# Kernel optimization log

Hardware: AMD Instinct MI355X
Metric: run time of the kernel (lower is better)

## Reference

```python
"""Hybrid bidirectional encoder trunk (DEPTH layers, one final RMSNorm).

Per layer:
  x += 0.5 * SwiGLU(RMSNorm(x))                                 macaron FFN, first half
  h  = RMSNorm(x); u = h @ W_in   single combined projection, columns split among
                                  conv-module GLU input, windowed-GQA q/k/v,
                                  neighbourhood-attention q/k/v, three branch gates
  yA = Conformer conv module (GLU -> depthwise conv31 -> LayerNorm -> swish -> pointwise)
  yB = banded windowed GQA (+-128 tokens, per-head sink logit, shared T5 bias) @ W_B
  yC = 2-D neighbourhood attention on the GRID_W-wide token grid (2-D rel. bias) @ W_C
  x += (sig(gA)*yA + sig(gB)*yB + sig(gC)*yC) @ W_out
  x += CrossAttn(RMSNorm(x), RMSNorm(mem))                      4 heads into 256 memory tokens
  x += 0.5 * SwiGLU(RMSNorm(x))                                 macaron FFN, second half

Inputs: x (BATCH, SEQ, D_MODEL), mem (BATCH, MEM_LEN, D_MODEL), per-layer weights stacked on a
leading DEPTH axis, one T5 bucket table (T5_BUCKETS, WIN_HEADS) shared by all layers.
Output: (BATCH, SEQ, D_MODEL).
"""
import jax
import jax.numpy as jnp
from jax import lax
import numpy as np

D_MODEL = 1024
BATCH = 8
SEQ = 4096
DEPTH = 2

MEM_LEN = 256
GRID_W = 64
EPS = 1e-6
NEG_INF = -1e30
HEAD_DIM = 64
D_FF = 11 * D_MODEL // 4
CONV_CH = D_MODEL // 4
CONV_WIDTH = 31
WIN_HEADS = (D_MODEL // 2) // HEAD_DIM
WIN_KV_HEADS = 2
WIN_GROUP = WIN_HEADS // WIN_KV_HEADS
WINDOW = 128
BLOCK = 128
T5_BUCKETS = 32
T5_MAX_DIST = 128
NA_HEADS = (D_MODEL // 4) // HEAD_DIM
NA_ROWS_MAX = 8
NA_COLS = 16
X_HEADS = 4
X_HEAD_DIM = D_MODEL // X_HEADS
N_BRANCH = 3
IN_WIDTHS = (2 * CONV_CH,
             WIN_HEADS * HEAD_DIM, WIN_KV_HEADS * HEAD_DIM, WIN_KV_HEADS * HEAD_DIM,
             NA_HEADS * HEAD_DIM, NA_HEADS * HEAD_DIM, NA_HEADS * HEAD_DIM,
             N_BRANCH * D_MODEL)
IN_WIDTH = sum(IN_WIDTHS)
IN_SPLITS = tuple(sum(IN_WIDTHS[:i + 1]) for i in range(len(IN_WIDTHS) - 1))


def rms_norm(x, g):
    xf = x.astype(jnp.float32)
    y = xf * lax.rsqrt(jnp.mean(xf * xf, axis=-1, keepdims=True) + EPS)
    return (y * g.astype(jnp.float32)).astype(x.dtype)


def layer_norm(x, g, b):
    xf = x.astype(jnp.float32)
    mu = jnp.mean(xf, axis=-1, keepdims=True)
    var = jnp.mean(jnp.square(xf - mu), axis=-1, keepdims=True)
    y = (xf - mu) * lax.rsqrt(var + EPS)
    return (y * g.astype(jnp.float32) + b.astype(jnp.float32)).astype(x.dtype)


def swiglu(x, w_gate, w_up, w_down):
    return (jax.nn.silu(x @ w_gate) * (x @ w_up)) @ w_down


def conformer_conv(u, dw_w, dw_b, ln_g, ln_b):
    a, gate = jnp.split(u, 2, axis=-1)
    z = a * jax.nn.sigmoid(gate)
    z = lax.conv_general_dilated(
        z, dw_w[:, None, :].astype(z.dtype), window_strides=(1,),
        padding=((CONV_WIDTH // 2, CONV_WIDTH // 2),),
        dimension_numbers=('NWC', 'WIO', 'NWC'),
        feature_group_count=CONV_CH) + dw_b
    z = layer_norm(z, ln_g, ln_b)
    return jax.nn.silu(z)


def t5_buckets(rel):
    half = T5_BUCKETS // 2
    max_exact = half // 2
    ret = (rel > 0).astype(np.int32) * half
    n = np.abs(rel)
    large = max_exact + (np.log(np.maximum(n, 1) / max_exact)
                         / np.log(T5_MAX_DIST / max_exact) * (half - max_exact)).astype(np.int32)
    large = np.minimum(large, half - 1)
    return ret + np.where(n < max_exact, n, large)


def windowed_gqa(q, k, v, sink, t5_table):
    bsz, seq = q.shape[0], q.shape[1]
    nblk = seq // BLOCK
    span = BLOCK + 2 * WINDOW
    rel = np.arange(span)[None, :] - WINDOW - np.arange(BLOCK)[:, None]
    band = np.abs(rel) <= WINDOW
    bias = jnp.transpose(t5_table[t5_buckets(rel)], (2, 0, 1)).astype(jnp.float32)
    bias = bias.reshape(WIN_KV_HEADS, WIN_GROUP, BLOCK, span)
    sink_g = sink.astype(jnp.float32).reshape(WIN_KV_HEADS, WIN_GROUP)[:, :, None, None]
    kp = jnp.pad(k, ((0, 0), (WINDOW, WINDOW), (0, 0), (0, 0)))
    vp = jnp.pad(v, ((0, 0), (WINDOW, WINDOW), (0, 0), (0, 0)))
    scale = HEAD_DIM ** -0.5

    def one_block(i):
        start = i * BLOCK
        qb = lax.dynamic_slice_in_dim(q, start, BLOCK, axis=1)
        kb = lax.dynamic_slice_in_dim(kp, start, span, axis=1)
        vb = lax.dynamic_slice_in_dim(vp, start, span, axis=1)
        s = jnp.einsum('bqkgd,bskd->bkgqs', qb, kb).astype(jnp.float32) * scale + bias
        kpos = start - WINDOW + jnp.arange(span)
        valid = jnp.logical_and(band, ((kpos >= 0) & (kpos < seq))[None, :])
        s = jnp.where(valid, s, NEG_INF)
        m = jnp.maximum(jnp.max(s, axis=-1, keepdims=True), sink_g)
        p = jnp.exp(s - m)
        p = p / (jnp.sum(p, axis=-1, keepdims=True) + jnp.exp(sink_g - m))
        o = jnp.einsum('bkgqs,bskd->bqkgd', p.astype(vb.dtype), vb)
        return o.reshape(bsz, BLOCK, WIN_HEADS * HEAD_DIM)

    out = lax.map(one_block, jnp.arange(nblk))
    return jnp.transpose(out, (1, 0, 2, 3)).reshape(bsz, seq, WIN_HEADS * HEAD_DIM)


def neighbourhood_attn(q, k, v, rpb):
    bsz, seq = q.shape[0], q.shape[1]
    rows = seq // GRID_W
    wr = min(NA_ROWS_MAX, rows)
    qg = q.reshape(bsz, rows, GRID_W, NA_HEADS, HEAD_DIM)
    kg = k.reshape(bsz, rows, GRID_W, NA_HEADS, HEAD_DIM)
    vg = v.reshape(bsz, rows, GRID_W, NA_HEADS, HEAD_DIM)
    col = np.arange(GRID_W)
    col_start = np.clip(col - NA_COLS // 2, 0, GRID_W - NA_COLS)
    col_idx = col_start[:, None] + np.arange(NA_COLS)[None, :]
    dcol = col_idx - col[:, None]
    rpb_c = rpb[:, :, dcol + NA_COLS - 1].astype(jnp.float32)
    scale = HEAD_DIM ** -0.5

    def one_row(r):
        rs = jnp.clip(r - wr // 2, 0, rows - wr)
        qr = lax.dynamic_index_in_dim(qg, r, axis=1, keepdims=False)
        kr = lax.dynamic_slice_in_dim(kg, rs, wr, axis=1)
        vr = lax.dynamic_slice_in_dim(vg, rs, wr, axis=1)
        kn = kr[:, :, col_idx]
        vn = vr[:, :, col_idx]
        drow = rs + jnp.arange(wr) - r
        bias = jnp.transpose(rpb_c[:, drow + NA_ROWS_MAX - 1], (0, 2, 1, 3))
        s = jnp.einsum('bchd,bwcjhd->bhcwj', qr, kn).astype(jnp.float32) * scale + bias
        p = jax.nn.softmax(s.reshape(bsz, NA_HEADS, GRID_W, wr * NA_COLS), axis=-1)
        p = p.reshape(bsz, NA_HEADS, GRID_W, wr, NA_COLS)
        o = jnp.einsum('bhcwj,bwcjhd->bchd', p.astype(vn.dtype), vn)
        return o.reshape(bsz, GRID_W, NA_HEADS * HEAD_DIM)

    out = lax.map(one_row, jnp.arange(rows))
    return jnp.transpose(out, (1, 0, 2, 3)).reshape(bsz, seq, NA_HEADS * HEAD_DIM)


def memory_cross_attn(h, mem_n, w_q, w_kv, w_o):
    bsz, seq = h.shape[0], h.shape[1]
    q = (h @ w_q).reshape(bsz, seq, X_HEADS, X_HEAD_DIM)
    k, v = jnp.split(mem_n @ w_kv, 2, axis=-1)
    k = k.reshape(bsz, -1, X_HEADS, X_HEAD_DIM)
    v = v.reshape(bsz, -1, X_HEADS, X_HEAD_DIM)
    s = jnp.einsum('bqhd,bmhd->bhqm', q, k).astype(jnp.float32) * (X_HEAD_DIM ** -0.5)
    p = jax.nn.softmax(s, axis=-1)
    o = jnp.einsum('bhqm,bmhd->bqhd', p.astype(v.dtype), v)
    return o.reshape(bsz, seq, X_HEADS * X_HEAD_DIM) @ w_o


def setup_inputs(seed: int = 0) -> dict:
    key = jax.random.key(seed)
    keys = iter(jax.random.split(key, 64))
    f32 = jnp.float32

    def w(shape, fan_in):
        return jax.random.normal(next(keys), shape, f32) * fan_in ** -0.5

    def gain(shape):
        return 1.0 + 0.02 * jax.random.normal(next(keys), shape, f32)

    def small(shape, s):
        return s * jax.random.normal(next(keys), shape, f32)

    L, D = DEPTH, D_MODEL
    return {
        'x': jax.random.normal(next(keys), (BATCH, SEQ, D), f32),
        'mem': jax.random.normal(next(keys), (BATCH, MEM_LEN, D), f32),
        'norm_ffn1': gain((L, D)),
        'ffn1_w_gate': w((L, D, D_FF), D),
        'ffn1_w_up': w((L, D, D_FF), D),
        'ffn1_w_down': w((L, D_FF, D), D_FF),
        'norm_mix': gain((L, D)),
        'w_in': w((L, D, IN_WIDTH), D),
        'conv_dw_w': w((L, CONV_WIDTH, CONV_CH), CONV_WIDTH),
        'conv_dw_b': small((L, CONV_CH), 0.02),
        'conv_ln_g': gain((L, CONV_CH)),
        'conv_ln_b': small((L, CONV_CH), 0.02),
        'conv_w_out': w((L, CONV_CH, D), CONV_CH),
        'win_sink': small((L, WIN_HEADS), 0.5),
        't5_bias': small((T5_BUCKETS, WIN_HEADS), 0.1),
        'win_w_out': w((L, WIN_HEADS * HEAD_DIM, D), WIN_HEADS * HEAD_DIM),
        'na_rpb': small((L, NA_HEADS, 2 * NA_ROWS_MAX - 1, 2 * NA_COLS - 1), 0.1),
        'na_w_out': w((L, NA_HEADS * HEAD_DIM, D), NA_HEADS * HEAD_DIM),
        'w_out': w((L, D, D), D),
        'norm_cross': gain((L, D)),
        'norm_mem': gain((L, D)),
        'cross_w_q': w((L, D, X_HEADS * X_HEAD_DIM), D),
        'cross_w_kv': w((L, D, 2 * X_HEADS * X_HEAD_DIM), D),
        'cross_w_o': w((L, X_HEADS * X_HEAD_DIM, D), X_HEADS * X_HEAD_DIM),
        'norm_ffn2': gain((L, D)),
        'ffn2_w_gate': w((L, D, D_FF), D),
        'ffn2_w_up': w((L, D, D_FF), D),
        'ffn2_w_down': w((L, D_FF, D), D_FF),
        'norm_final': gain((D,)),
    }


def reference(x, mem, norm_ffn1, ffn1_w_gate, ffn1_w_up, ffn1_w_down, norm_mix, w_in,
              conv_dw_w, conv_dw_b, conv_ln_g, conv_ln_b, conv_w_out, win_sink, t5_bias,
              win_w_out, na_rpb, na_w_out, w_out, norm_cross, norm_mem, cross_w_q,
              cross_w_kv, cross_w_o, norm_ffn2, ffn2_w_gate, ffn2_w_up, ffn2_w_down,
              norm_final):
    bsz, seq, _ = x.shape
    for l in range(DEPTH):
        x = x + 0.5 * swiglu(rms_norm(x, norm_ffn1[l]), ffn1_w_gate[l], ffn1_w_up[l], ffn1_w_down[l])
        h = rms_norm(x, norm_mix[l])
        u_a, bq, bk, bv, cq, ck, cv, gates = jnp.split(h @ w_in[l], IN_SPLITS, axis=-1)
        y_a = conformer_conv(u_a, conv_dw_w[l], conv_dw_b[l], conv_ln_g[l], conv_ln_b[l]) @ conv_w_out[l]
        y_b = windowed_gqa(
            bq.reshape(bsz, seq, WIN_KV_HEADS, WIN_GROUP, HEAD_DIM),
            bk.reshape(bsz, seq, WIN_KV_HEADS, HEAD_DIM),
            bv.reshape(bsz, seq, WIN_KV_HEADS, HEAD_DIM),
            win_sink[l], t5_bias) @ win_w_out[l]
        y_c = neighbourhood_attn(
            cq.reshape(bsz, seq, NA_HEADS, HEAD_DIM),
            ck.reshape(bsz, seq, NA_HEADS, HEAD_DIM),
            cv.reshape(bsz, seq, NA_HEADS, HEAD_DIM),
            na_rpb[l]) @ na_w_out[l]
        g = jax.nn.sigmoid(gates).reshape(bsz, seq, N_BRANCH, D_MODEL)
        y = g[:, :, 0] * y_a + g[:, :, 1] * y_b + g[:, :, 2] * y_c
        x = x + y @ w_out[l]
        x = x + memory_cross_attn(rms_norm(x, norm_cross[l]), rms_norm(mem, norm_mem[l]),
                                  cross_w_q[l], cross_w_kv[l], cross_w_o[l])
        x = x + 0.5 * swiglu(rms_norm(x, norm_ffn2[l]), ffn2_w_gate[l], ffn2_w_up[l], ffn2_w_down[l])
    return rms_norm(x, norm_final)
```

## Files before the change

kernel.hip:

```cpp
#include <hip/hip_runtime.h>
#include <hip/hip_cooperative_groups.h>
#include <cstdio>
#include <cstdint>
#include <type_traits>
namespace cg = cooperative_groups;

#ifndef REP_Y
#define REP_Y 1
#endif
#ifndef REP_P0
#define REP_P0 1
#endif
#ifndef REP_UP
#define REP_UP 1
#endif
#ifndef REP_MIX
#define REP_MIX 1
#endif
#ifndef REP_CROSS
#define REP_CROSS 1
#endif
#ifndef REP_NORM
#define REP_NORM 1
#endif
// ... 231 lines not shown
                    for (int n = 0; n < 2; ++n) { acc[ai][bj][m][n] = acc[ai][bj][m][n] * rs;
                        mx = fmaxf(fmaxf(mx, fmaxf(acc[ai][bj][m][n][0], acc[ai][bj][m][n][1])), fmaxf(acc[ai][bj][m][n][2], acc[ai][bj][m][n][3])); }
                mx = fmaxf(mx, __int_as_float(__builtin_amdgcn_ds_bpermute((lane ^ 16) << 2, __float_as_int(mx))));
                mx = fmaxf(mx, __int_as_float(__builtin_amdgcn_ds_bpermute((lane ^ 32) << 2, __float_as_int(mx))));
                if (fq == 0) rmax[rl * 4 + wc] = mx; }
        asm volatile("s_waitcnt lgkmcnt(0)" ::: "memory"); __builtin_amdgcn_s_barrier(); asm volatile("" ::: "memory");
#pragma unroll
        for (int ai = 0; ai < 2; ++ai)
#pragma unroll
            for (int m = 0; m < 4; ++m) { const int rl = rl0 + ai * 128 + m * 16;
                const f32x4 m4 = *(const LAS f32x4*)(rmax + rl * 4); const float mx = fmaxf(fmaxf(m4[0], m4[1]), fmaxf(m4[2], m4[3])); float sm = 0.f;
#pragma unroll
                for (int bj = 0; bj < 2; ++bj)
#pragma unroll
                    for (int n = 0; n < 2; ++n)
#pragma unroll
                        for (int i = 0; i < 4; ++i) { const float p = __builtin_amdgcn_exp2f(acc[ai][bj][m][n][i] - mx); acc[ai][bj][m][n][i] = p; sm += p; }
                sm += __int_as_float(__builtin_amdgcn_ds_bpermute((lane ^ 16) << 2, __float_as_int(sm)));
                sm += __int_as_float(__builtin_amdgcn_ds_bpermute((lane ^ 32) << 2, __float_as_int(sm)));
                if (fq == 0) rsum[rl * 4 + wc] = sm; }
        asm volatile("s_waitcnt lgkmcnt(0)" ::: "memory"); __builtin_amdgcn_s_barrier(); asm volatile("" ::: "memory");
#pragma unroll
        for (int ai = 0; ai < 2; ++ai)
#pragma unroll
            for (int m = 0; m < 4; ++m) { const int rl = rl0 + ai * 128 + m * 16;
                const f32x4 s4 = *(const LAS f32x4*)(rsum + rl * 4); const float inv = 1.f / ((s4[0] + s4[1]) + (s4[2] + s4[3]));
                bf16_t* p = P + (size_t)(u.pm * 256 + rl) * D + col0;
#pragma unroll
                for (int bj = 0; bj < 2; ++bj) { const f32x4 a = acc[ai][bj][m][0] * inv, b = acc[ai][bj][m][1] * inv;
                    u32x4 w; w.x = pk2(a[0], a[1]); w.y = pk2(a[2], a[3]); w.z = pk2(b[0], b[1]); w.w = pk2(b[2], b[3]); *(u32x4*)(p + bj * 128) = w; } }
        asm volatile("s_waitcnt lgkmcnt(0)" ::: "memory"); __builtin_amdgcn_s_barrier(); asm volatile("" ::: "memory");
    }
};
struct EpiWin { static constexpr bool PERM = true, HOOK = false; bf16_t* U; bf16_t* KFB; bf16_t* KFC; bf16_t* VFB; bf16_t* VFC; bf16_t* GB; const u64* ss; LAS unsigned char* xl;
    DI void operator()(const Acc& acc_in, const Unit& u, int wr, int wc, int fr, int fq) const {
        const int rl0 = wr * 64 + fr, cl0 = wc * 32 + 8 * fq, pn = u.pn;
        Acc acc;
#pragma unroll
        for (int ai = 0; ai < 2; ++ai)
#pragma unroll
            for (int m = 0; m < 4; ++m) { const float rs = rsqrtf((float)ss[u.pm * 256 + rl0 + ai * 128 + m * 16] * SS_INV + EPS);
#pragma unroll
                for (int bj = 0; bj < 2; ++bj)
#pragma unroll
                    for (int n = 0; n < 2; ++n) acc[ai][bj][m][n] = acc_in[ai][bj][m][n] * rs; }
        const int bb = u.pm >> 4, s0 = (u.pm & 15) * 256;
        if (pn < 2) {
#pragma unroll
            for (int ai = 0; ai < 2; ++ai)
#pragma unroll
                for (int m = 0; m < 4; ++m) { bf16_t* p = U + (size_t)(u.pm * 256 + rl0 + ai * 128 + m * 16) * UP + UC_Z + pn * 128 + cl0; float v[8];
#pragma unroll
                    for (int n = 0; n < 2; ++n)
#pragma unroll
                        for (int i = 0; i < 4; ++i) v[n * 4 + i] = acc[ai][0][m][n][i] * sigm(acc[ai][1][m][n][i]);
                    u32x4 w; w.x = pk2(v[0], v[1]); w.y = pk2(v[2], v[3]); w.z = pk2(v[4], v[5]); w.w = pk2(v[6], v[7]); *(u32x4*)p = w; }
        } else if (pn == 4 || pn == 6 || pn == 7) {
            const int s4k = (wc & 1) * 2 + (fq >> 1), hik = fq & 1;
#pragma unroll
            for (int ai = 0; ai < 2; ++ai)
#pragma unroll
                for (int m = 0; m < 4; ++m) {
                    const int tokb = s0 + ai * 128 + wr * 64 + m * 16, chunk = tokb >> 5, r32k = (tokb & 31) + fr;
                    const int jv = m & 1;
#pragma unroll
                    for (int bj = 0; bj < 2; ++bj) {
                        const f32x4 a = acc[ai][bj][m][0], b = acc[ai][bj][m][1];
                        const bool isK = (pn == 6) || (pn == 4 && bj == 0);
                        if (isK) {
                            const int bh = (pn == 4) ? (bb * 2 + (wc >> 1)) : (bb * 4 + bj * 2 + (wc >> 1));
                            bf16_t* dst = (pn == 4 ? KFB : KFC) + ((size_t)(bh * 128 + chunk) * 4 + s4k) * 512 + (hik * 32 + r32k) * 8;
                            u32x4 w; w.x = pk2(a[0], a[1]); w.y = pk2(a[2], a[3]); w.z = pk2(b[0], b[1]); w.w = pk2(b[2], b[3]); *(u32x4*)dst = w;
                        } else {
                            const int bh = (pn == 4) ? (bb * 2 + (wc >> 1)) : (bb * 4 + bj * 2 + (wc >> 1));
                            const int dtv = wc & 1, lane_ = fq * 16 + fr, drv = lane_ & 31, hv = lane_ >> 5;
                            LAS bf16_t* scr = (LAS bf16_t*)(xl + (wr * 4 + wc) * 1024);
                            { u32x4 w; w.x = pk2(a[0], a[1]); w.y = pk2(a[2], a[3]); w.z = pk2(b[0], b[1]); w.w = pk2(b[2], b[3]); *(LAS u32x4*)(scr + fr * 32 + 8 * fq) = w; }
                            unsigned short tv[8];
#pragma unroll
                            for (int i = 0; i < 8; ++i) tv[i] = scr[(8 * (i >> 2) + 4 * hv + (i & 3)) * 32 + drv];
                            u32x4 o; o.x = (unsigned)tv[0] | ((unsigned)tv[1] << 16); o.y = (unsigned)tv[2] | ((unsigned)tv[3] << 16); o.z = (unsigned)tv[4] | ((unsigned)tv[5] << 16); o.w = (unsigned)tv[6] | ((unsigned)tv[7] << 16);
                            *(u32x4*)((pn == 4 ? VFB : VFC) + (((size_t)(bh * 128 + chunk) * 2 + dtv) * 2 + jv) * 512 + lane_ * 8) = o;
                        } } }
        } else if (pn >= 8) {
            bf16_t* gp = GB + ((size_t)(((pn - 8) >> 2) * 128 + u.pm) * 4 + ((pn - 8) & 3)) * 65536 + (size_t)(wr * 4 + wc) * 8192 + (fq * 16 + fr) * 8;
#pragma unroll
            for (int ai = 0; ai < 2; ++ai)
#pragma unroll
                for (int m = 0; m < 4; ++m)
#pragma unroll
                    for (int bj = 0; bj < 2; ++bj) { const f32x4 a = acc[ai][bj][m][0], b = acc[ai][bj][m][1];
                        u32x4 w; w.x = pk2(einv(a[0]), einv(a[1])); w.y = pk2(einv(a[2]), einv(a[3])); w.z = pk2(einv(b[0]), einv(b[1])); w.w = pk2(einv(b[2]), einv(b[3]));
                        *(u32x4*)(gp + (ai * 8 + m * 2 + bj) * 512) = w; }
        } else {
            const bool gate = false;
            const int uc = pn == 2 ? UC_BQ : pn == 3 ? UC_BQ + 256 : UC_CQ;
#pragma unroll
            for (int ai = 0; ai < 2; ++ai)
#pragma unroll
                for (int m = 0; m < 4; ++m) { bf16_t* p = U + (size_t)(u.pm * 256 + rl0 + ai * 128 + m * 16) * UP + uc + cl0;
#pragma unroll
                    for (int bj = 0; bj < 2; ++bj) { f32x4 a = acc[ai][bj][m][0], b = acc[ai][bj][m][1];
                        if (gate) {
#pragma unroll
                            for (int i = 0; i < 4; ++i) { a[i] = sigm(a[i]); b[i] = sigm(b[i]); } }
                        u32x4 w; w.x = pk2(a[0], a[1]); w.y = pk2(a[2], a[3]); w.z = pk2(b[0], b[1]); w.w = pk2(b[2], b[3]); *(u32x4*)(p + bj * 128) = w; } }
        }
    }
};
DI void unpack8(const u32x4 w, float (&g)[8]) { g[0] = bflo(w.x); g[1] = bfhi(w.x); g[2] = bflo(w.y); g[3] = bfhi(w.y); g[4] = bflo(w.z); g[5] = bfhi(w.z); g[6] = bflo(w.w); g[7] = bfhi(w.w); }
struct EpiYF { static constexpr bool PERM = true, HOOK = true; bf16_t* Y; const bf16_t* GB;
    DI const bf16_t* gtile(int br, const Unit& u, int wr, int wc, int fr, int fq) const { return GB + ((size_t)(br * 128 + u.pm) * 4 + u.pn) * 65536 + (size_t)(wr * 4 + wc) * 8192 + (fq * 16 + fr) * 8; }
    DI void hook(Acc& acc, const Unit& u, int t, int wr, int wc, int fr, int fq) const {
        const int br = (t == 4) ? 0 : 1;
        const bf16_t* gn = gtile(br, u, wr, wc, fr, fq); const bf16_t* gd = gtile(br + 1, u, wr, wc, fr, fq);
// ... 60 lines not shown
    for (int j = 0; j < 4; ++j) { const int n = (lane >> 3) + 8 * j; const LAS float* s = scr + (8 * c) * 33 + n;
        u32x4 o; o.x = pk2(s[0 * 33], s[1 * 33]); o.y = pk2(s[2 * 33], s[3 * 33]); o.z = pk2(s[4 * 33], s[5 * 33]); o.w = pk2(s[6 * 33], s[7 * 33]);
        *(u32x4*)(WT + (size_t)(rowbase + n) * ldw + k0 + 8 * c) = o; }
    asm volatile("s_waitcnt lgkmcnt(0)" ::: "memory");
}
DI void rms_row_bf16(const float* xrow, const float* g, bf16_t* orow, int lane) {
    const f32x4* xr = (const f32x4*)xrow + lane; const f32x4* gr = (const f32x4*)g + lane;
    f32x4 v[4]; float s = 0.f;
#pragma unroll
    for (int j = 0; j < 4; ++j) { v[j] = xr[64 * j]; s += (v[j].x * v[j].x + v[j].y * v[j].y) + (v[j].z * v[j].z + v[j].w * v[j].w); }
    const float rstd = 1.f / sqrtf(wave_sum(s, lane) * (1.f / D) + EPS);
    u32x2* o8 = (u32x2*)orow + lane;
#pragma unroll
    for (int j = 0; j < 4; ++j) { const f32x4 gg = gr[64 * j]; u32x2 w; w.x = pk2(v[j].x * rstd * gg.x, v[j].y * rstd * gg.y); w.y = pk2(v[j].z * rstd * gg.z, v[j].w * rstd * gg.w); o8[64 * j] = w; }
}
DI void norm_phase(const float* X, const float* g, bf16_t* XN, int gw, int ngw, int lane) {
    for (int m = gw; m < M; m += ngw) rms_row_bf16(X + (size_t)m * D, g, XN + (size_t)m * D, lane);
}

DI void conv_unit(LAS unsigned char* lds, const bf16_t* U, bf16_t* MIX, const float* dw_w, const float* dw_b, const float* ln_g, const float* ln_b, int b, int tc, int tid, int wid, int lane) {
    LAS bf16_t* zt = (LAS bf16_t*)lds;
    LAS float* cv = (LAS float*)(lds + 49152);
    const int tok0 = tc * 64;
    {
        u32x4 v[6];
#pragma unroll
        for (int i = 0; i < 6; ++i) { const int row = (tid >> 5) + 16 * i, t = tok0 - 15 + row; v[i] = (u32x4){0u, 0u, 0u, 0u};
            if (row < 94 && t >= 0 && t < SEQ) v[i] = *(const u32x4*)(U + (size_t)(b * SEQ + t) * UP + UC_Z + (tid & 31) * 8); }
#pragma unroll
        for (int i = 0; i < 6; ++i) { const int row = (tid >> 5) + 16 * i; if (row < 94) *(LAS u32x4*)(zt + row * 256 + (tid & 31) * 8) = v[i]; }
    }
    __syncthreads();
    {
        typedef float f32x2 __attribute__((ext_vector_type(2)));
        const int cp = tid & 127, tl0 = (tid >> 7) * 16;
        f32x2 w[31];
#pragma unroll
        for (int j = 0; j < 31; ++j) w[j] = *(const f32x2*)(dw_w + j * 256 + 2 * cp);
        const f32x2 bias = *(const f32x2*)(dw_b + 2 * cp);
#pragma unroll 1
        for (int pass = 0; pass < 2; ++pass) { const int tp0 = tl0 + pass * 8;
            f32x2 zv[38];
#pragma unroll
            for (int i = 0; i < 38; ++i) { const unsigned u = *(const LAS unsigned*)(zt + (tp0 + i) * 256 + 2 * cp); zv[i] = (f32x2){bflo(u), bfhi(u)}; }
#pragma unroll
            for (int t = 0; t < 8; ++t) { f32x2 a = bias;
#pragma unroll
                for (int j = 0; j < 31; ++j) a += zv[t + j] * w[j];
                *(LAS f32x2*)(cv + (tp0 + t) * 256 + 2 * cp) = a; }
        }
    }
    __syncthreads();
    {
        const f32x4 g4 = *(const f32x4*)(ln_g + lane * 4), b4 = *(const f32x4*)(ln_b + lane * 4);
        f32x4 x[8]; float s[8];
#pragma unroll
        for (int i = 0; i < 8; ++i) { x[i] = *(const LAS f32x4*)(cv + (wid + 8 * i) * 256 + lane * 4); s[i] = (x[i].x + x[i].y) + (x[i].z + x[i].w); }
#pragma unroll
        for (int o = 1; o < 64; o <<= 1)
#pragma unroll
            for (int i = 0; i < 8; ++i) s[i] += shx(s[i], o, lane);
#pragma unroll
        for (int i = 0; i < 8; ++i) { x[i] = x[i] - s[i] * (1.f / 256.f); s[i] = (x[i].x * x[i].x + x[i].y * x[i].y) + (x[i].z * x[i].z + x[i].w * x[i].w); }
#pragma unroll
        for (int o = 1; o < 64; o <<= 1)
#pragma unroll
            for (int i = 0; i < 8; ++i) s[i] += shx(s[i], o, lane);
#pragma unroll
        for (int i = 0; i < 8; ++i) { const int tl = wid + 8 * i; const float rstd = 1.f / sqrtf(s[i] * (1.f / 256.f) + EPS);
            f32x4 y = x[i] * rstd * g4 + b4;
            y.x *= sigm(y.x); y.y *= sigm(y.y); y.z *= sigm(y.z); y.w *= sigm(y.w);
            u32x2 o; o.x = pk2(y.x, y.y); o.y = pk2(y.z, y.w);
            *(u32x2*)(MIX + (size_t)(b * SEQ + tok0 + tl) * D + lane * 4) = o; }
    }
    __syncthreads();
}

#define MFMA32(a, b, c) __builtin_amdgcn_mfma_f32_32x32x16_bf16((a), (b), (c), 0, 0, 0)
template <int MODE>
DI void attn_unit(const bf16_t* __restrict__ U, const bf16_t* __restrict__ KF, const bf16_t* __restrict__ VF, bf16_t* __restrict__ MIX, const LAS float* tab, int b, int st, int h, int lane, float sink2) {
    const int r32 = lane & 31, hi = lane >> 5, q0 = st * 32;
    constexpr int QCOL = MODE ? UC_CQ : UC_BQ, OCOL = MODE ? 768 : 256, NKH = MODE ? 4 : 2, NCH = MODE ? 16 : 9;
// ... 76 lines not shown
    const float den = l + (MODE ? 0.f : __builtin_amdgcn_exp2f(sink2 - mrun));
    const float inv = 1.f / den;
    bf16_t* op = MIX + (size_t)(b * SEQ + q0 + r32) * D + OCOL + h * 64 + 4 * hi;
#pragma unroll
    for (int g = 0; g < 4; ++g) {
        u32x2 a; a.x = pk2(o0[4 * g] * inv, o0[4 * g + 1] * inv); a.y = pk2(o0[4 * g + 2] * inv, o0[4 * g + 3] * inv); *(u32x2*)(op + 8 * g) = a;
        u32x2 c; c.x = pk2(o1[4 * g] * inv, o1[4 * g + 1] * inv); c.y = pk2(o1[4 * g + 2] * inv, o1[4 * g + 3] * inv); *(u32x2*)(op + 32 + 8 * g) = c; }
}

DI void na_row_unit(const bf16_t* __restrict__ U, const bf16_t* __restrict__ KF, const bf16_t* __restrict__ VF, bf16_t* __restrict__ MIX, const LAS float* tab, int b, int qrow, int h, int lane) {
    const int r32 = lane & 31, hi = lane >> 5;
    const bf16_t* qp = U + (size_t)(b * SEQ + qrow * 64 + r32) * UP + UC_CQ + h * 64 + 8 * hi;
    bf16x8 qf[2][4];
#pragma unroll
    for (int sb = 0; sb < 2; ++sb)
#pragma unroll
        for (int s = 0; s < 4; ++s) qf[sb][s] = *(const bf16x8*)(qp + (size_t)sb * 32 * UP + 16 * s);
    const bf16_t* kbase = KF + (size_t)(b * 4 + h) * (SEQ * 64) + lane * 8;
    const bf16_t* vbase = VF + (size_t)(b * 4 + h) * (SEQ * 64) + lane * 8;
    float mrun[2] = {-30000.f, -30000.f}, l[2] = {0.f, 0.f};
    f32x16 o[2][2];
#pragma unroll
    for (int sb = 0; sb < 2; ++sb)
#pragma unroll
        for (int r = 0; r < 16; ++r) { o[sb][0][r] = 0.f; o[sb][1][r] = 0.f; }
    const float SC = 0.125f * LOG2E;
    const int rs = min(max(qrow - 4, 0), 56);
    bf16x8 kf[2][4], vf[2][4];
#define NLOAD(slot, c) do { const bf16_t* kp_ = kbase + (size_t)((rs + ((c) >> 1)) * 2 + ((c) & 1)) * 2048; const bf16_t* vp_ = vbase + (size_t)((rs + ((c) >> 1)) * 2 + ((c) & 1)) * 2048; \
        _Pragma("unroll") for (int s4 = 0; s4 < 4; ++s4) { kf[slot][s4] = *(const bf16x8*)(kp_ + 512 * s4); vf[slot][s4] = *(const bf16x8*)(vp_ + 512 * s4); } } while (0)
    NLOAD(0, 0);
    auto chunk = [&](const int c, auto slot_c) __attribute__((always_inline)) {
        constexpr int SLOT = decltype(slot_c)::value;
        __builtin_amdgcn_iglp_opt(0);
        if (c + 1 < 16) NLOAD(SLOT ^ 1, c + 1);
        const int kcb = (c & 1) * 32 + 4 * hi, drow = rs + (c >> 1) - qrow;
#pragma unroll
        for (int sb = 0; sb < 2; ++sb) {
            const int qc = sb * 32 + r32, cs = min(max(qc - 8, 0), 48);
            f32x16 s;
#pragma unroll
            for (int r = 0; r < 16; ++r) s[r] = 0.f;
#pragma unroll
            for (int s4 = 0; s4 < 4; ++s4) s = MFMA32(kf[SLOT][s4], qf[sb][s4], s);
            if (SLOT != sb) {
                const LAS float* tp = tab + (h * 15 + drow + 7) * 31 + 15 - qc + kcb;
                const int rel0 = kcb - cs, R0 = sb ? 12 : 0;
                float t4[4];
#pragma unroll
                for (int i = 0; i < 4; ++i) { const int r = R0 + i; const bool ok = (unsigned)(rel0 + (r & 3) + 8 * (r >> 2)) < 16u;
                    const float bv = tp[(r & 3) + 8 * (r >> 2)]; t4[i] = ok ? s[r] * SC + bv : -1e30f; }
                float mx = fmaxf(fmaxf(t4[0], t4[1]), fmaxf(t4[2], t4[3]));
                mx = xh_max(mx);
                if (__builtin_amdgcn_ballot_w64(mx > mrun[sb] + 8.f) != 0ull) {
                    const float mnew = fmaxf(mrun[sb], mx), alpha = __builtin_amdgcn_exp2f(mrun[sb] - mnew);
                    mrun[sb] = mnew; l[sb] *= alpha;
#pragma unroll
                    for (int r = 0; r < 16; ++r) { o[sb][0][r] *= alpha; o[sb][1][r] *= alpha; } }
                const float mref = mrun[sb];
                float ps = 0.f;
#pragma unroll
                for (int i = 0; i < 4; ++i) { t4[i] = __builtin_amdgcn_exp2f(t4[i] - mref); ps += t4[i]; }
                l[sb] += ps;
                u32x4 w; w.x = 0u; w.y = 0u; w.z = 0u; w.w = 0u;
                if (sb == 0) { w.x = pk2(t4[0], t4[1]); w.y = pk2(t4[2], t4[3]); } else { w.z = pk2(t4[0], t4[1]); w.w = pk2(t4[2], t4[3]); }
                const bf16x8 pb = __builtin_bit_cast(bf16x8, w);
                o[sb][0] = MFMA32(vf[SLOT][sb], pb, o[sb][0]);
// ... 39 lines not shown
        float lt = xh_sum(l[sb]);
        const float inv = 1.f / lt;
        bf16_t* op = MIX + (size_t)(b * SEQ + qrow * 64 + sb * 32 + r32) * D + 768 + h * 64 + 4 * hi;
#pragma unroll
        for (int g = 0; g < 4; ++g) {
            u32x2 a; a.x = pk2(o[sb][0][4 * g] * inv, o[sb][0][4 * g + 1] * inv); a.y = pk2(o[sb][0][4 * g + 2] * inv, o[sb][0][4 * g + 3] * inv); *(u32x2*)(op + 8 * g) = a;
            u32x2 c; c.x = pk2(o[sb][1][4 * g] * inv, o[sb][1][4 * g + 1] * inv); c.y = pk2(o[sb][1][4 * g + 2] * inv, o[sb][1][4 * g + 3] * inv); *(u32x2*)(op + 32 + 8 * g) = c; }
    }
}

DI void win_pair_unit(const bf16_t* __restrict__ U, const bf16_t* __restrict__ KF, const bf16_t* __restrict__ VF, bf16_t* __restrict__ MIX, const LAS float* tab, int b, int st, int hp, int lane, float sinkA, float sinkB) {
    const int r32 = lane & 31, hi = lane >> 5, q0 = st * 32, h0 = hp * 2, kh = hp >> 1;
    const bf16_t* qp = U + (size_t)(b * SEQ + q0 + r32) * UP + UC_BQ + h0 * 64 + 8 * hi;
    bf16x8 qf[2][4];
#pragma unroll
    for (int hh = 0; hh < 2; ++hh)
#pragma unroll
        for (int s = 0; s < 4; ++s) qf[hh][s] = *(const bf16x8*)(qp + hh * 64 + 16 * s);
    const bf16_t* kbase = KF + (size_t)(b * 2 + kh) * (SEQ * 64) + lane * 8;
    const bf16_t* vbase = VF + (size_t)(b * 2 + kh) * (SEQ * 64) + lane * 8;
    float mrun[2] = {sinkA, sinkB}, l[2] = {0.f, 0.f};
    f32x16 o[2][2];
#pragma unroll
    for (int hh = 0; hh < 2; ++hh)
#pragma unroll
        for (int r = 0; r < 16; ++r) { o[hh][0][r] = 0.f; o[hh][1][r] = 0.f; }
    const float SC = 0.125f * LOG2E;
    bf16x8 kf[2][4], vf[2][4];
#define WLOAD(slot, c) do { const int kvc_ = min(max(q0 - 128 + 32 * (c), 0), SEQ - 32); const bf16_t* kp_ = kbase + (size_t)(kvc_ >> 5) * 2048; const bf16_t* vp_ = vbase + (size_t)(kvc_ >> 5) * 2048; \
        _Pragma("unroll") for (int s4 = 0; s4 < 4; ++s4) { kf[slot][s4] = *(const bf16x8*)(kp_ + 512 * s4); vf[slot][s4] = *(const bf16x8*)(vp_ + 512 * s4); } } while (0)
    WLOAD(0, 0);
    auto chunk = [&](const int c, auto slot_c) __attribute__((always_inline)) {
        constexpr int SLOT = decltype(slot_c)::value;
        __builtin_amdgcn_iglp_opt(0);
        if (c + 1 < 9) WLOAD(SLOT ^ 1, c + 1);
        const int kv0 = q0 - 128 + 32 * c;
        if (c >= 9 || kv0 < 0 || kv0 >= SEQ) return;
        const int base = kv0 - q0 + 4 * hi - r32 + 128;
#pragma unroll
        for (int hh = 0; hh < 2; ++hh) {
            f32x16 s;
#pragma unroll
            for (int r = 0; r < 16; ++r) s[r] = 0.f;
#pragma unroll
            for (int s4 = 0; s4 < 4; ++s4) s = MFMA32(kf[SLOT][s4], qf[hh][s4], s);
            const LAS float* tp = tab + (h0 + hh) * 257;
            float t[16];
            if (c == 0 || c == 8) {
#pragma unroll
                for (int r = 0; r < 16; ++r) { const int idx = base + (r & 3) + 8 * (r >> 2); const bool ok = (unsigned)idx <= 256u;
                    const float bv = tp[ok ? idx : 0]; t[r] = ok ? s[r] * SC + bv : -1e30f; }
            } else {
#pragma unroll
                for (int r = 0; r < 16; ++r) t[r] = s[r] * SC + tp[base + (r & 3) + 8 * (r >> 2)];
            }
            float mx = t[0];
#pragma unroll
            for (int r = 1; r < 16; ++r) mx = fmaxf(mx, t[r]);
            mx = xh_max(mx);
            if (__builtin_amdgcn_ballot_w64(mx > mrun[hh] + 8.f) != 0ull) {
                const float mnew = fmaxf(mrun[hh], mx), alpha = __builtin_amdgcn_exp2f(mrun[hh] - mnew);
                mrun[hh] = mnew; l[hh] *= alpha;
#pragma unroll
                for (int r = 0; r < 16; ++r) { o[hh][0][r] *= alpha; o[hh][1][r] *= alpha; } }
            const float mref = mrun[hh];
            float ps = 0.f;
#pragma unroll
// ... 85 lines not shown
#pragma unroll
            for (int i = 0; i < 8; ++i) *(LAS u32x4*)(l0 + (hf * 8 + i) * 16 * PITCH) = vv[i];
            asm volatile("" ::: "memory"); }
    }
    __syncthreads();
    bf16_t* op = OX + (size_t)(b * SEQ + q0 + r32) * D + h * 256 + 4 * hi;
#pragma unroll 1
    for (int dt = 0; dt < 8; ++dt) {
        f32x16 o;
#pragma unroll
        for (int r = 0; r < 16; ++r) o[r] = 0.f;
#pragma unroll
        for (int c = 0; c < 8; ++c)
#pragma unroll
            for (int j = 0; j < 2; ++j) { const bf16x8 vf = *(const LAS bf16x8*)(lds + (dt * 32 + r32) * PITCH + (32 * c + 16 * j + 8 * hi) * 2); o = MFMA32(vf, pb[c][j], o); }
#pragma unroll
        for (int g = 0; g < 4; ++g) { u32x2 a; a.x = pk2(o[4 * g] * inv, o[4 * g + 1] * inv); a.y = pk2(o[4 * g + 2] * inv, o[4 * g + 3] * inv); *(u32x2*)(op + dt * 32 + 8 * g) = a; }
    }
    __syncthreads();
}


#define XB_TMO      128
#define XB_XCNT(j)  (256  + 64 * (j))
#define XB_XSUB(j)  (1280 + 64 * (j))
#define XB_XGEN(j)  (2304 + 64 * (j))
#define XB_TOP      3328
#define XB_TOPGEN   3392
#define XCD_BAR_WORDS 3456
#define XB_SPIN_CAP (1u << 22)
DI unsigned xb_ld(unsigned* p)              { return __hip_atomic_load(p, __ATOMIC_RELAXED, __HIP_MEMORY_SCOPE_AGENT); }
DI unsigned xb_add(unsigned* p, unsigned v) { return __hip_atomic_fetch_add(p, v, __ATOMIC_RELAXED, __HIP_MEMORY_SCOPE_AGENT); }
DI unsigned xb_xcc_id() { return (unsigned)__builtin_amdgcn_s_getreg((3 << 11) | 20) & 0xFu; }
#define XB_SPIN(cond, bar) do { unsigned _sp = 0; while (cond) { __builtin_amdgcn_s_sleep(4); \
    if ((++_sp & 255u) == 0u) { if (xb_ld(&(bar)[XB_TMO])) break; if (_sp > XB_SPIN_CAP) { atomicAdd(&(bar)[XB_TMO], 1u); break; } } } } while (0)
DI void xcd_barrier_complete(unsigned* bar, unsigned x, unsigned& nloc, unsigned& nx) {
    const unsigned G = gridDim.x * gridDim.y * gridDim.z;
    unsigned sum, cnt, mine, sp = 0u;
    for (;;) {
        sum = 0u; cnt = 0u; mine = 0u;
#pragma unroll
        for (unsigned j = 0; j < 16; ++j) { const unsigned c = xb_ld(&bar[XB_XCNT(j)]); sum += c; cnt += (c > 0u) ? 1u : 0u; mine = (j == x) ? c : mine; }
        if (sum == G) break;
        __builtin_amdgcn_s_sleep(1);
        if ((++sp & 255u) == 0u) { if (xb_ld(&bar[XB_TMO])) break; if (sp > XB_SPIN_CAP) { atomicAdd(&bar[XB_TMO], 1u); break; } }
    }
    nloc = mine > 0u ? mine : 1u; nx = cnt > 0u ? cnt : 1u;
}
DI void xcd_barrier(unsigned* bar, volatile LAS unsigned* st, int tid) {
    asm volatile("s_waitcnt vmcnt(0)" ::: "memory");
    __syncthreads();
    int tl = threadIdx.x; asm volatile("" : "+v"(tl));
    if (tl == 0) {
        const unsigned x = xb_xcc_id();
        __builtin_amdgcn_s_waitcnt(0);
        unsigned nloc = st[0], nx = st[1];
        if (nloc == 0u) { xcd_barrier_complete(bar, x, nloc, nx); st[0] = nloc; st[1] = nx; }
        const unsigned old = xb_add(&bar[XB_XSUB(x)], 1u);
        const unsigned gen = old / nloc;
        if (old + 1u == (gen + 1u) * nloc) {
            __builtin_amdgcn_fence(__ATOMIC_RELEASE, "agent");
            asm volatile("s_waitcnt vmcnt(0)" ::: "memory");
            const unsigned og = xb_add(&bar[XB_TOP], 1u);
            const unsigned tg = og / nx;
            if (og + 1u == (tg + 1u) * nx) xb_add(&bar[XB_TOPGEN], 1u);
            else XB_SPIN(xb_ld(&bar[XB_TOPGEN]) == tg, bar);
            __builtin_amdgcn_fence(__ATOMIC_ACQUIRE, "agent");
// ... 106 lines not shown
                }
            }
        }
        PHASE_END
        PHASE_BEGIN
        {
            pg8::Gemm g{WSB(WS_U), WSB(wlo) + WO_1D, DFF, DFF, DFF}; pg8::StaticOrder S; S.init(M, D, G, bx);
            EpiResid E{WSB(WS_XB), SSP(1), 0.5f};
            pg8::gemm_phase<EpiResid, true>(lds, g, S, E);
            if (l == 0) {
                bf16_t* WX = (bf16_t*)X + (size_t)32 * 1024 * 1024;
#pragma unroll 1
                for (int id = bx; id < 512; id += G) {
                    const int kind = id >> 8, rem = id & 255, l2 = rem >> 7, b = (rem >> 4) & 7, hh = (rem >> 2) & 3, q = rem & 3;
                    const bf16_t* KVl = WSB(WS_KX) + (size_t)l2 * 2048 * 2048 + (size_t)(b * 256) * 2048;
                    const bf16_t* wl2 = WSB(WS_W) + (size_t)l2 * W_LAYER;
                    bf16_t* outm = WX + ((size_t)kind * 16 + l2 * 8 + b) * (1024 * 1024);
                    if (kind == 0) {
                        pg8::Gemm g2{KVl + hh * 256, wl2 + WO_CQ + hh * 256, 2048, D, 256}; pg8::StaticOrder S2; S2.init(256, 1024, 4, q);
                        EpiBf16 E2{outm + (size_t)(hh * 256) * 1024, 1024, nullptr};
                        pg8::gemm_phase<EpiBf16, true>(lds, g2, S2, E2);
                    } else {
                        pg8::Gemm g2{wl2 + WO_COO + hh * 256, KVl + 1024 + hh * 256, D, 2048, 256}; pg8::StaticOrder S2; S2.init(1024, 256, 4, q);
                        EpiBf16 E2{outm + hh * 256, 1024, nullptr};
                        pg8::gemm_phase<EpiBf16, true>(lds, g2, S2, E2);
                    }
                }
            }
        }
        PHASE_END
        PHASE_BEGIN
        {
            pg8::Gemm g{WSB(WS_XB), WSB(wlo) + WO_IN, D, D, D}; pg8::StaticOrder S; S.init(M, NIN, G, bx);
            EpiWin E{WSB(WS_U), WSB(WS_VTB), WSB(WS_VTC), WSB(WS_VFB), WSB(WS_VFC), WSB(WS_G), SSP(1), lds + LDS_XCH};
            pg8::gemm_phase<EpiWin, true>(lds, g, S, E);
        }
        PHASE_END
        PHASE_BEGIN
        {
            bf16_t* Ub = WSB(WS_U); bf16_t* MIX = (bf16_t*)X;
            LAS float* t5tab = (LAS float*)(lds + 114688);
            LAS float* rpbtab = (LAS float*)(lds + 114688 + 8224);
            { const float* t5 = INP(14); const float* rpb = INP(16) + (size_t)l * 4 * 15 * 31;
            for (int i = tid; i < 8 * 257; i += 512) { const int hh = i / 257, rel = i % 257 - 128, n = rel < 0 ? -rel : rel;
                const int bk = (rel > 0 ? 16 : 0) + (n < 8 ? n : n < 12 ? 8 : n < 16 ? 9 : n < 23 ? 10 : n < 32 ? 11 : n < 46 ? 12 : n < 64 ? 13 : n < 91 ? 14 : 15);
                t5tab[i] = t5[bk * 8 + hh] * LOG2E; }
            for (int i = tid; i < 4 * 15 * 31; i += 512) rpbtab[i] = rpb[i] * LOG2E; }
            __syncthreads();
            for (int rep = 0; rep < REP_MIX; ++rep) {
            for (int cu = bx; cu < BATCH * 64; cu += G)
                conv_unit(lds, Ub, MIX, INP(8) + (size_t)l * 31 * 256, INP(9) + l * 256, INP(10) + l * 256, INP(11) + l * 256, cu >> 6, cu & 63, tid, wid, lane);
            { const bf16_t* KFB = WSB(WS_VTB); const bf16_t* VFB = WSB(WS_VFB); const float* sink = INP(13) + l * 8;
            for (int u = gw; u < BATCH * 128 * 4; u += ngw) { const int hp = u & 3, st = (u >> 2) & 127, b = u >> 9;
                win_pair_unit(Ub, KFB, VFB, MIX, t5tab, b, st, hp, lane, sink[2 * hp] * LOG2E, sink[2 * hp + 1] * LOG2E); } }
            { const bf16_t* KFC = WSB(WS_VTC); const bf16_t* VFC = WSB(WS_VFC);
            int t3 = threadIdx.x; asm volatile("" : "+v"(t3)); const int lane3 = t3 & 63, gw3 = bx * 8 + __builtin_amdgcn_readfirstlane(t3 >> 6);
            for (int u = gw3; u < BATCH * 64 * 4; u += ngw) { const int hh = u & 3, qr = (u >> 2) & 63, b = u >> 8;
                na_row_unit(Ub, KFC, VFC, MIX, rpbtab, b, qr, hh, lane3); } }
            }
            __syncthreads();
        }
        PHASE_END
        PHASE_BEGIN
        {
            const bf16_t* MIX = (const bf16_t*)X;
            pg8::StaticOrder S; S.init(M, D, G, bx);
            pg8::Gemm g{MIX, WSB(wlo) + WO_CO, D, D, D}; EpiYF E{WSB(WS_Y), WSB(WS_G)};
            for (int rep = 0; rep < REP_Y; ++rep) pg8::gemm_phase<EpiYF, true>(lds, g, S, E);
        }
        PHASE_END
        PHASE_BEGIN
        {
            pg8::Gemm g{WSB(WS_Y), WSB(wlo) + WO_OUT, D, D, D}; pg8::StaticOrder S; S.init(M, D, G, bx);
            EpiResid E{WSB(WS_XB), SSP(2), 1.0f};
            pg8::gemm_phase<EpiResid, true>(lds, g, S, E);
        }
        PHASE_END
        PHASE_BEGIN
        {
            const bf16_t* WX = (const bf16_t*)X + (size_t)32 * 1024 * 1024;
            pg8::Gemm g{WSB(WS_XB), WX + (size_t)(l * 8) * (1024 * 1024), D, D, D, (size_t)1024 * 1024}; pg8::StaticOrder S; S.init(M, D, G, bx);
            EpiSoftmax E{WSB(WS_QX), SSP(2), (LAS float*)(lds + LDS_XCH)};
            pg8::gemm_phase<EpiSoftmax, true>(lds, g, S, E);
        }
        PHASE_END
        PHASE_BEGIN
        {
            const bf16_t* WX = (const bf16_t*)X + (size_t)32 * 1024 * 1024;
            pg8::Gemm g{WSB(WS_QX), WX + (size_t)(16 + l * 8) * (1024 * 1024), D, D, D, (size_t)1024 * 1024}; pg8::StaticOrder S; S.init(M, D, G, bx);
// ... 64 lines not shown
```

Before: 3.888 ms.

## Rework V epilogue stores, conv channel mapping, spin sleep, and XCD-aware unit order

The V-transpose epilogue drops its LDS scratch round-trip and writes scattered 16-bit values straight to global memory in the permuted layout. The depthwise conv is remapped from two channels per thread to one channel per thread, with 16 tokens per pass. It also removes iglp_opt scheduling hints from the attention chunk loops, shortens the barrier spin sleep, and remaps block indices so consecutive work units land on the same XCD for better L2 locality. The scalar 2-byte global stores are less coalesced and may cost more than the LDS transpose they replace.

```diff
diff --git a/kernel.hip b/kernel.hip
--- a/kernel.hip
+++ b/kernel.hip
@@ -287,7 +287,7 @@
         asm volatile("s_waitcnt lgkmcnt(0)" ::: "memory"); __builtin_amdgcn_s_barrier(); asm volatile("" ::: "memory");
     }
 };
-struct EpiWin { static constexpr bool PERM = true, HOOK = false; bf16_t* U; bf16_t* KFB; bf16_t* KFC; bf16_t* VFB; bf16_t* VFC; bf16_t* GB; const u64* ss; LAS unsigned char* xl;
+struct EpiWin { static constexpr bool PERM = true, HOOK = false; bf16_t* U; bf16_t* KFB; bf16_t* KFC; bf16_t* VFB; bf16_t* VFC; bf16_t* GB; const u64* ss;
     DI void operator()(const Acc& acc_in, const Unit& u, int wr, int wc, int fr, int fq) const {
         const int rl0 = wr * 64 + fr, cl0 = wc * 32 + 8 * fq, pn = u.pn;
         Acc acc;
@@ -317,7 +317,7 @@
 #pragma unroll
                 for (int m = 0; m < 4; ++m) {
                     const int tokb = s0 + ai * 128 + wr * 64 + m * 16, chunk = tokb >> 5, r32k = (tokb & 31) + fr;
-                    const int jv = m & 1;
+                    const int slot = tslot(fr), hiv = slot >> 3, iv = slot & 7, jv = m & 1;
 #pragma unroll
                     for (int bj = 0; bj < 2; ++bj) {
                         const f32x4 a = acc[ai][bj][m][0], b = acc[ai][bj][m][1];
@@ -328,14 +328,10 @@
                             u32x4 w; w.x = pk2(a[0], a[1]); w.y = pk2(a[2], a[3]); w.z = pk2(b[0], b[1]); w.w = pk2(b[2], b[3]); *(u32x4*)dst = w;
                         } else {
                             const int bh = (pn == 4) ? (bb * 2 + (wc >> 1)) : (bb * 4 + bj * 2 + (wc >> 1));
-                            const int dtv = wc & 1, lane_ = fq * 16 + fr, drv = lane_ & 31, hv = lane_ >> 5;
-                            LAS bf16_t* scr = (LAS bf16_t*)(xl + (wr * 4 + wc) * 1024);
-                            { u32x4 w; w.x = pk2(a[0], a[1]); w.y = pk2(a[2], a[3]); w.z = pk2(b[0], b[1]); w.w = pk2(b[2], b[3]); *(LAS u32x4*)(scr + fr * 32 + 8 * fq) = w; }
-                            unsigned short tv[8];
-#pragma unroll
-                            for (int i = 0; i < 8; ++i) tv[i] = scr[(8 * (i >> 2) + 4 * hv + (i & 3)) * 32 + drv];
-                            u32x4 o; o.x = (unsigned)tv[0] | ((unsigned)tv[1] << 16); o.y = (unsigned)tv[2] | ((unsigned)tv[3] << 16); o.z = (unsigned)tv[4] | ((unsigned)tv[5] << 16); o.w = (unsigned)tv[6] | ((unsigned)tv[7] << 16);
-                            *(u32x4*)((pn == 4 ? VFB : VFC) + (((size_t)(bh * 128 + chunk) * 2 + dtv) * 2 + jv) * 512 + lane_ * 8) = o;
+                            const int dtv = wc & 1, dr0 = 8 * fq;
+                            bf16_t* dst = (pn == 4 ? VFB : VFC) + (((size_t)(bh * 128 + chunk) * 2 + dtv) * 2 + jv) * 512 + (hiv * 32 + dr0) * 8 + iv;
+#pragma unroll
+                            for (int i = 0; i < 4; ++i) { dst[i * 8] = (bf16_t)(pk2(a[i], 0.f) & 0xffffu); dst[(4 + i) * 8] = (bf16_t)(pk2(b[i], 0.f) & 0xffffu); }
                         } } }
         } else if (pn >= 8) {
             bf16_t* gp = GB + ((size_t)(((pn - 8) >> 2) * 128 + u.pm) * 4 + ((pn - 8) & 3)) * 65536 + (size_t)(wr * 4 + wc) * 8192 + (fq * 16 + fr) * 8;
@@ -462,22 +458,22 @@
     }
     __syncthreads();
     {
-        typedef float f32x2 __attribute__((ext_vector_type(2)));
-        const int cp = tid & 127, tl0 = (tid >> 7) * 16;
-        f32x2 w[31];
-#pragma unroll
-        for (int j = 0; j < 31; ++j) w[j] = *(const f32x2*)(dw_w + j * 256 + 2 * cp);
-        const f32x2 bias = *(const f32x2*)(dw_b + 2 * cp);
+        const int c = tid & 255, half = tid >> 8;
+        float w[31];
+#pragma unroll
+        for (int j = 0; j < 31; ++j) w[j] = dw_w[j * 256 + c];
+        const float bias = dw_b[c];
 #pragma unroll 1
-        for (int pass = 0; pass < 2; ++pass) { const int tp0 = tl0 + pass * 8;
-            f32x2 zv[38];
-#pragma unroll
-            for (int i = 0; i < 38; ++i) { const unsigned u = *(const LAS unsigned*)(zt + (tp0 + i) * 256 + 2 * cp); zv[i] = (f32x2){bflo(u), bfhi(u)}; }
-#pragma unroll
-            for (int t = 0; t < 8; ++t) { f32x2 a = bias;
+        for (int pass = 0; pass < 2; ++pass) {
+            const int tl0 = half * 32 + pass * 16;
+            float zv[46];
+#pragma unroll
+            for (int i = 0; i < 46; ++i) zv[i] = __uint_as_float((unsigned)zt[(tl0 + i) * 256 + c] << 16);
+#pragma unroll
+            for (int t = 0; t < 16; ++t) { float a = bias;
 #pragma unroll
                 for (int j = 0; j < 31; ++j) a += zv[t + j] * w[j];
-                *(LAS f32x2*)(cv + (tp0 + t) * 256 + 2 * cp) = a; }
+                cv[(tl0 + t) * 256 + c] = a; }
         }
     }
     __syncthreads();
@@ -620,7 +616,6 @@
     NLOAD(0, 0);
     auto chunk = [&](const int c, auto slot_c) __attribute__((always_inline)) {
         constexpr int SLOT = decltype(slot_c)::value;
-        __builtin_amdgcn_iglp_opt(0);
         if (c + 1 < 16) NLOAD(SLOT ^ 1, c + 1);
         const int kcb = (c & 1) * 32 + 4 * hi, drow = rs + (c >> 1) - qrow;
 #pragma unroll
@@ -726,7 +721,6 @@
     WLOAD(0, 0);
     auto chunk = [&](const int c, auto slot_c) __attribute__((always_inline)) {
         constexpr int SLOT = decltype(slot_c)::value;
-        __builtin_amdgcn_iglp_opt(0);
         if (c + 1 < 9) WLOAD(SLOT ^ 1, c + 1);
         const int kv0 = q0 - 128 + 32 * c;
         if (c >= 9 || kv0 < 0 || kv0 >= SEQ) return;
@@ -878,7 +872,7 @@
 DI unsigned xb_ld(unsigned* p)              { return __hip_atomic_load(p, __ATOMIC_RELAXED, __HIP_MEMORY_SCOPE_AGENT); }
 DI unsigned xb_add(unsigned* p, unsigned v) { return __hip_atomic_fetch_add(p, v, __ATOMIC_RELAXED, __HIP_MEMORY_SCOPE_AGENT); }
 DI unsigned xb_xcc_id() { return (unsigned)__builtin_amdgcn_s_getreg((3 << 11) | 20) & 0xFu; }
-#define XB_SPIN(cond, bar) do { unsigned _sp = 0; while (cond) { __builtin_amdgcn_s_sleep(4); \
+#define XB_SPIN(cond, bar) do { unsigned _sp = 0; while (cond) { __builtin_amdgcn_s_sleep(1); \
     if ((++_sp & 255u) == 0u) { if (xb_ld(&(bar)[XB_TMO])) break; if (_sp > XB_SPIN_CAP) { atomicAdd(&(bar)[XB_TMO], 1u); break; } } } } while (0)
 DI void xcd_barrier_complete(unsigned* bar, unsigned x, unsigned& nloc, unsigned& nx) {
     const unsigned G = gridDim.x * gridDim.y * gridDim.z;
@@ -1051,7 +1045,7 @@
         PHASE_BEGIN
         {
             pg8::Gemm g{WSB(WS_XB), WSB(wlo) + WO_IN, D, D, D}; pg8::StaticOrder S; S.init(M, NIN, G, bx);
-            EpiWin E{WSB(WS_U), WSB(WS_VTB), WSB(WS_VTC), WSB(WS_VFB), WSB(WS_VFC), WSB(WS_G), SSP(1), lds + LDS_XCH};
+            EpiWin E{WSB(WS_U), WSB(WS_VTB), WSB(WS_VTC), WSB(WS_VFB), WSB(WS_VFC), WSB(WS_G), SSP(1)};
             pg8::gemm_phase<EpiWin, true>(lds, g, S, E);
         }
         PHASE_END
@@ -1067,13 +1061,14 @@
             for (int i = tid; i < 4 * 15 * 31; i += 512) rpbtab[i] = rpb[i] * LOG2E; }
             __syncthreads();
             for (int rep = 0; rep < REP_MIX; ++rep) {
-            for (int cu = bx; cu < BATCH * 64; cu += G)
+            const int vbx = (G % 8 == 0) ? (bx & 7) * (G >> 3) + (bx >> 3) : bx;
+            for (int cu = vbx; cu < BATCH * 64; cu += G)
                 conv_unit(lds, Ub, MIX, INP(8) + (size_t)l * 31 * 256, INP(9) + l * 256, INP(10) + l * 256, INP(11) + l * 256, cu >> 6, cu & 63, tid, wid, lane);
             { const bf16_t* KFB = WSB(WS_VTB); const bf16_t* VFB = WSB(WS_VFB); const float* sink = INP(13) + l * 8;
-            for (int u = gw; u < BATCH * 128 * 4; u += ngw) { const int hp = u & 3, st = (u >> 2) & 127, b = u >> 9;
+            for (int u = vbx * 8 + wid; u < BATCH * 128 * 4; u += ngw) { const int hp = u & 3, st = (u >> 2) & 127, b = u >> 9;
                 win_pair_unit(Ub, KFB, VFB, MIX, t5tab, b, st, hp, lane, sink[2 * hp] * LOG2E, sink[2 * hp + 1] * LOG2E); } }
             { const bf16_t* KFC = WSB(WS_VTC); const bf16_t* VFC = WSB(WS_VFC);
-            int t3 = threadIdx.x; asm volatile("" : "+v"(t3)); const int lane3 = t3 & 63, gw3 = bx * 8 + __builtin_amdgcn_readfirstlane(t3 >> 6);
+            int t3 = threadIdx.x; asm volatile("" : "+v"(t3)); const int lane3 = t3 & 63, gw3 = vbx * 8 + __builtin_amdgcn_readfirstlane(t3 >> 6);
             for (int u = gw3; u < BATCH * 64 * 4; u += ngw) { const int hh = u & 3, qr = (u >> 2) & 63, b = u >> 8;
                 na_row_unit(Ub, KFC, VFC, MIX, rpbtab, b, qr, hh, lane3); } }
             }
```

Result: no change. 3.868 ms (-0.5%).
